# Optimization experiments

Measured on AMD Instinct MI355X. Metric: run time of the kernel, lower is better.

The kernel has to match this reference:

```python
"""Two layers of a hybrid decoder trunk with parallel head groups (Hymba-style).

Each layer applies two sandwich-normalised, adaLN-modulated sub-layers:
  1. token mixing: one combined input projection whose columns are split into
     (a) sliding-window GQA with learned per-head attention sinks and partial
         rotary (first quarter of each head dim), window 128, banded blocks;
     (b) a causal multi-scale pooling mixer (trailing means over 2/4/8/16
         positions minus the token, per-group linear map, per-channel scale);
     head-group outputs are concatenated and passed through one output projection.
  2. channel mixing: dense SwiGLU FFN.

Inputs:  x (BATCH, SEQ, D_MODEL) float32, c (BATCH, D_MODEL) float32,
         positions (BATCH, SEQ) int32, plus per-layer parameters stacked on a
         leading DEPTH axis.
Output:  (BATCH, SEQ, D_MODEL) residual stream after DEPTH layers.
"""
import jax, jax.numpy as jnp
from jax import lax
import numpy as np

D_MODEL = 1024
BATCH = 8
SEQ = 8192
DEPTH = 2

MIX_WIDTH = D_MODEL
ATTN_WIDTH = MIX_WIDTH // 2
POOL_WIDTH = MIX_WIDTH - ATTN_WIDTH
HEAD_DIM = 64
N_HEADS = ATTN_WIDTH // HEAD_DIM
N_KV_HEADS = 2
GROUP = N_HEADS // N_KV_HEADS
KV_WIDTH = N_KV_HEADS * HEAD_DIM
WINDOW = 128
BLOCK = 128
ROT_DIM = HEAD_DIM // 4
ROPE_THETA = 500000.0
POOL_WINDOWS = (2, 4, 8, 16)
N_POOL_GROUPS = len(POOL_WINDOWS)
POOL_GROUP_WIDTH = POOL_WIDTH // N_POOL_GROUPS
IN_WIDTH = ATTN_WIDTH + 2 * KV_WIDTH + POOL_WIDTH
D_FF = ((int(np.ceil(8 * D_MODEL / 3)) + 255) // 256) * 256
N_MOD = 6
EPS = 1e-6
NEG_INF = -1e30


def rms_norm(x, g):
    xf = x.astype(jnp.float32)
    y = xf * lax.rsqrt(jnp.mean(xf * xf, axis=-1, keepdims=True) + EPS)
    return (y * g.astype(jnp.float32)).astype(x.dtype)


def partial_rotary(t, positions):
    inv_freq = ROPE_THETA ** (-jnp.arange(0, ROT_DIM, 2, dtype=jnp.float32) / ROT_DIM)
    ang = positions.astype(jnp.float32)[:, :, None] * inv_freq
    cos = jnp.cos(ang)[:, :, None, :]
    sin = jnp.sin(ang)[:, :, None, :]
    tf = t.astype(jnp.float32)
    half = ROT_DIM // 2
    t1, t2, rest = tf[..., :half], tf[..., half:ROT_DIM], tf[..., ROT_DIM:]
    rot = jnp.concatenate([t1 * cos - t2 * sin, t2 * cos + t1 * sin, rest], axis=-1)
    return rot.astype(t.dtype)


def sliding_window_attention_with_sinks(q, k, v, sinks):
    B, S = q.shape[0], q.shape[1]
    nb = S // BLOCK
    qb = q.reshape(B, nb, BLOCK, N_KV_HEADS, GROUP, HEAD_DIM)
    kb = k.reshape(B, nb, BLOCK, N_KV_HEADS, HEAD_DIM)
    vb = v.reshape(B, nb, BLOCK, N_KV_HEADS, HEAD_DIM)
    pad = ((0, 0), (1, 0), (0, 0), (0, 0), (0, 0))
    k_cat = jnp.concatenate([jnp.pad(kb, pad)[:, :-1], kb], axis=2)
    v_cat = jnp.concatenate([jnp.pad(vb, pad)[:, :-1], vb], axis=2)
    scores = jnp.einsum("bnqkgd,bnskd->bnkgqs", qb, k_cat).astype(jnp.float32)
    scores = scores * (HEAD_DIM ** -0.5)
    qi = jnp.arange(BLOCK)[:, None]
    kj = jnp.arange(2 * BLOCK)[None, :]
    diff = qi + BLOCK - kj
    blk = jnp.arange(nb)[:, None, None]
    key_abs = blk * BLOCK + kj[None] - BLOCK
    valid = (diff[None] >= 0) & (diff[None] < WINDOW) & (key_abs >= 0)
    scores = jnp.where(valid[None, :, None, None], scores, NEG_INF)
    sink = jnp.broadcast_to(
        sinks.astype(jnp.float32).reshape(1, 1, N_KV_HEADS, GROUP, 1, 1),
        scores.shape[:-1] + (1,))
    probs = jax.nn.softmax(jnp.concatenate([scores, sink], axis=-1), axis=-1)[..., :-1]
    out = jnp.einsum("bnkgqs,bnskd->bnqkgd", probs.astype(v.dtype), v_cat)
    return out.reshape(B, S, N_HEADS * HEAD_DIM)


def causal_pool_mixer(u, pool_w, pool_scale):
    S = u.shape[1]
    t = jnp.arange(S, dtype=jnp.float32)[None, :, None]
    outs = []
    for gi, w in enumerate(POOL_WINDOWS):
        ug = u[..., gi * POOL_GROUP_WIDTH:(gi + 1) * POOL_GROUP_WIDTH].astype(jnp.float32)
        cs = jnp.pad(jnp.cumsum(ug, axis=1), ((0, 0), (1, 0), (0, 0)))
        upper = cs[:, 1:]
        lower = jnp.pad(cs, ((0, 0), (w - 1, 0), (0, 0)))[:, :S]
        count = jnp.minimum(t + 1.0, float(w))
        pooled = (upper - lower) / count - ug
        outs.append(jnp.einsum("bsc,cd->bsd", pooled.astype(u.dtype), pool_w[gi]))
    return jnp.concatenate(outs, axis=-1) * pool_scale


def setup_inputs(seed: int = 0) -> dict:
    key = jax.random.key(seed)
    ks = jax.random.split(key, 20)
    f32 = jnp.float32
    def nrm(k, shape, scale):
        return jax.random.normal(k, shape, f32) * scale
    x = jax.random.normal(ks[0], (BATCH, SEQ, D_MODEL), f32)
    c = jax.random.normal(ks[1], (BATCH, D_MODEL), f32)
    offsets = jax.random.randint(ks[2], (BATCH, 1), 0, 4096, dtype=jnp.int32)
    positions = (offsets + jnp.arange(SEQ, dtype=jnp.int32)[None, :]).astype(jnp.int32)
    return {
        "x": x,
        "c": c,
        "positions": positions,
        "ada_w": nrm(ks[3], (DEPTH, D_MODEL, N_MOD * D_MODEL), D_MODEL ** -0.5),
        "ada_b": nrm(ks[4], (DEPTH, N_MOD * D_MODEL), 0.02),
        "w_in": nrm(ks[5], (DEPTH, D_MODEL, IN_WIDTH), D_MODEL ** -0.5),
        "b_in": nrm(ks[6], (DEPTH, IN_WIDTH), 0.02),
        "sinks": nrm(ks[7], (DEPTH, N_HEADS), 1.0),
        "pool_w": nrm(ks[8], (DEPTH, N_POOL_GROUPS, POOL_GROUP_WIDTH, POOL_GROUP_WIDTH), POOL_GROUP_WIDTH ** -0.5),
        "pool_scale": 1.0 + nrm(ks[9], (DEPTH, POOL_WIDTH), 0.1),
        "w_out": nrm(ks[10], (DEPTH, MIX_WIDTH, D_MODEL), MIX_WIDTH ** -0.5),
        "w_gate": nrm(ks[11], (DEPTH, D_MODEL, D_FF), D_MODEL ** -0.5),
        "w_up": nrm(ks[12], (DEPTH, D_MODEL, D_FF), D_MODEL ** -0.5),
        "w_down": nrm(ks[13], (DEPTH, D_FF, D_MODEL), D_FF ** -0.5),
        "g_pre_mix": 1.0 + nrm(ks[14], (DEPTH, D_MODEL), 0.02),
        "g_post_mix": 1.0 + nrm(ks[15], (DEPTH, D_MODEL), 0.02),
        "g_pre_ffn": 1.0 + nrm(ks[16], (DEPTH, D_MODEL), 0.02),
        "g_post_ffn": 1.0 + nrm(ks[17], (DEPTH, D_MODEL), 0.02),
    }


def reference(x, c, positions, ada_w, ada_b, w_in, b_in, sinks, pool_w, pool_scale,
              w_out, w_gate, w_up, w_down, g_pre_mix, g_post_mix, g_pre_ffn, g_post_ffn):
    B, S = x.shape[0], x.shape[1]
    c_act = jax.nn.silu(c)
    for l in range(DEPTH):
        mod = c_act @ ada_w[l] + ada_b[l]
        shift_m, scale_m, gate_m, shift_f, scale_f, gate_f = [
            m[:, None, :] for m in jnp.split(mod, N_MOD, axis=-1)]

        h = rms_norm(x, g_pre_mix[l]) * (1.0 + scale_m) + shift_m
        proj = h @ w_in[l] + b_in[l]
        q, k, v, u = jnp.split(
            proj, [ATTN_WIDTH, ATTN_WIDTH + KV_WIDTH, ATTN_WIDTH + 2 * KV_WIDTH], axis=-1)
        q = partial_rotary(q.reshape(B, S, N_HEADS, HEAD_DIM), positions)
        k = partial_rotary(k.reshape(B, S, N_KV_HEADS, HEAD_DIM), positions)
        v = v.reshape(B, S, N_KV_HEADS, HEAD_DIM)
        attn_out = sliding_window_attention_with_sinks(q, k, v, sinks[l])
        pool_out = causal_pool_mixer(u, pool_w[l], pool_scale[l])
        mix = jnp.concatenate([attn_out, pool_out], axis=-1) @ w_out[l]
        x = x + gate_m * rms_norm(mix, g_post_mix[l])

        h = rms_norm(x, g_pre_ffn[l]) * (1.0 + scale_f) + shift_f
        f = (jax.nn.silu(h @ w_gate[l]) * (h @ w_up[l])) @ w_down[l]
        x = x + gate_f * rms_norm(f, g_post_ffn[l])
    return x
```

## Files before the change

### kernel.hip

```cpp
#include <hip/hip_runtime.h>
#include <hip/hip_cooperative_groups.h>
#include <cstdio>
#include <cstdint>
namespace cg = cooperative_groups;
#define LAS __attribute__((address_space(3)))
namespace pg8 {
#define PG8_LAS __attribute__((address_space(3)))
typedef unsigned short bf16_t;
typedef short bf16x8 __attribute__((ext_vector_type(8)));
typedef float f32x4 __attribute__((ext_vector_type(4)));
typedef unsigned u32x4 __attribute__((ext_vector_type(4)));
constexpr int BM = 256, BK = 64, HALF = 128, HTB = HALF * BK * 2  , STAGE_BYTES = 8 * HTB, NXCD = 8, WGM = 8;

__host__ __device__ __forceinline__ int lds_byte(int r, int c) { const int st = (r >> 4) * 2 + (c >> 5), rr = r & 15, cc = c & 31, ob = rr * 64 + cc * 2; return st * 1024 + (ob ^ (((ob >> 9) & 1) << 5)); }
__host__ __device__ __forceinline__ void stage_rc(int b, int& R, int& C) { const int st = b / 1024, sb = b % 1024, swz = sb ^ (((sb >> 9) & 1) << 5); R = (st >> 1) * 16 + swz / 64; C = (st & 1) * 32 + (swz % 64) / 2; }
__host__ __device__ __forceinline__ int perm32(int rho) { const int n = rho >> 4, i = rho & 15; return 8 * (i >> 2) + 4 * n + (i & 3); }

struct Unit { int pm, pn; };
struct Gemm { const bf16_t* A; const bf16_t* Bt; int M, N, K; };

struct StaticOrder {
    int nM, nN, nwg, G, c;
    __host__ __device__ void init(int M, int N, int G_, int c_) { nM = M / BM; nN = N / BM; nwg = nM * nN; G = G_; c = c_; }
    __host__ __device__ bool next(int i, Unit& u) const {
// ... 369 lines not shown
    __device__ __forceinline__ void done(const Unit&) const {}
};
}

__device__ __forceinline__ void transpose_item(const float* W, int K, int N, bf16* WT, int drow0, LAS float* scr, int k0, int n0, int lane, float wscale = 1.0f) {
#pragma unroll
    for (int ih = 0; ih < 32; ih += 16) {
        float tv[16];
#pragma unroll
        for (int i = 0; i < 16; ++i) tv[i] = __builtin_nontemporal_load(W + (size_t)(k0 + 2 * (ih + i) + (lane >> 5)) * N + n0 + (lane & 31));
#pragma unroll
        for (int i = 0; i < 16; ++i) scr[(2 * (ih + i) + (lane >> 5)) * 33 + (lane & 31)] = tv[i] * wscale;
    }
    asm volatile("s_waitcnt lgkmcnt(0)" ::: "memory");
    const int c = lane & 7;
#pragma unroll
    for (int j = 0; j < 4; ++j) { const int n = (lane >> 3) + 8 * j; const LAS float* s = scr + (8 * c) * 33 + n;
        v4u o; o.x = pk2(s[0 * 33], s[1 * 33]); o.y = pk2(s[2 * 33], s[3 * 33]); o.z = pk2(s[4 * 33], s[5 * 33]); o.w = pk2(s[6 * 33], s[7 * 33]);
        *(v4u*)(WT + (size_t)(drow0 + n) * K + k0 + 8 * c) = o; }
    asm volatile("s_waitcnt lgkmcnt(0)" ::: "memory");
}

__device__ __forceinline__ void prologue(const Args& a, LAS unsigned char* lds) {
    int tid_ = threadIdx.x; asm volatile("" : "+v"(tid_)); const int tid = tid_, lane = tid & 63, wave = tid >> 6;
    unsigned char* ws = a.ws;
    __syncthreads();
    {
        LAS float* sc = (LAS float*)lds;
        for (int i = tid; i < NB * DM; i += 512) { const float v = a.c[i]; sc[i] = v / (1.0f + __expf(-v)); }
        __syncthreads();
        float* modp = (float*)(ws + WS_MODP);
        for (int item = blockIdx.x; item < DEPTH * KCH * 12; item += gridDim.x) {
            const int l = item / (KCH * 12), r = item % (KCH * 12), kc = r / 12, cb = r % 12, n = cb * 512 + tid;
            constexpr int KPI = DM / KCH;
            const float* w = a.ada_w + ((size_t)l * DM + kc * KPI) * NMODW + n;
            float acc[8];
#pragma unroll
            for (int b = 0; b < 8; ++b) acc[b] = 0.f;
#pragma unroll 1
            for (int kh = 0; kh < KPI; kh += 16) {
                float wv[16];
#pragma unroll
                for (int k = 0; k < 16; ++k) wv[k] = __builtin_nontemporal_load(w + (size_t)(kh + k) * NMODW);
#pragma unroll
                for (int k = 0; k < 16; ++k) {
                    const LAS float* sp = sc + kc * KPI + kh + k;
#pragma unroll
                    for (int b = 0; b < 8; ++b) acc[b] += sp[b * DM] * wv[k];
                    if ((k & 3) == 3) asm volatile("" ::: "memory");
                }
            }
#pragma unroll
            for (int b = 0; b < 8; ++b) modp[((size_t)(l * KCH + kc) * 8 + b) * NMODW + n] = acc[b];
        }
        __syncthreads();
    }
    {
        float* cs = (float*)(ws + WS_CS);
        for (int idx = blockIdx.x * 512 + tid; idx < T * 8; idx += gridDim.x * 512) {
            const int row = idx >> 3, j = idx & 7;
            const double rev = (double)a.pos[row] * c_inv_freq[j] * 0.15915494309189535;
            const float fr = (float)(rev - floor(rev));
            cs[(size_t)row * 16 + j] = __builtin_amdgcn_cosf(fr);
            cs[(size_t)row * 16 + 8 + j] = __builtin_amdgcn_sinf(fr);
        }
    }
    {
        LAS float* scr = (LAS float*)(lds + wave * 16384);
        const int gw = blockIdx.x * 8 + wave, ngw = gridDim.x * 8;
        constexpr int I_IN = 16 * 40, I_OUT = 16 * 32, I_G = 16 * 88, I_D = 44 * 32, I_P = 4 * 8;
        constexpr int PER_L = I_IN + I_OUT + 2 * I_G + I_D + I_P;
        for (int it = gw; it < DEPTH * PER_L; it += ngw) {
            const int l = it / PER_L; int r = it % PER_L;
            unsigned char* wl = ws + WS_W + (size_t)l * W_LAYER;
            if (r < I_IN) { const int kb = r / 40, nb = r % 40; transpose_item(a.w_in + (size_t)l * DM * INW, DM, INW, (bf16*)(wl + W_IN), 32 * nb, scr, 64 * kb, 32 * nb, lane); continue; } r -= I_IN;
            if (r < I_OUT) { const int kb = r / 32, nb = r % 32; transpose_item(a.w_out + (size_t)l * DM * DM, DM, DM, (bf16*)(wl + W_OUT), 32 * nb, scr, 64 * kb, 32 * nb, lane); continue; } r -= I_OUT;
            if (r < 2 * I_G) { const int up = r >= I_G; if (up) r -= I_G; const int kb = r / 88, nb = r % 88, n0 = 32 * nb;
                transpose_item((up ? a.w_up : a.w_gate) + (size_t)l * DM * DFF, DM, DFF, (bf16*)(wl + W_GU), 256 * (n0 >> 7) + (n0 & 127) + (up ? 128 : 0), scr, 64 * kb, n0, lane, up ? -0.6931471805599453f : -1.4426950408889634f); continue; } r -= 2 * I_G;
            if (r < I_D) { const int kb = r / 32, nb = r % 32; transpose_item(a.w_down + (size_t)l * DFF * DM, DFF, DM, (bf16*)(wl + W_DN), 32 * nb, scr, 64 * kb, 32 * nb, lane); continue; } r -= I_D;
            { const int gi = r / 8, q = r % 8, kb = q / 4, nb = q % 4;
              transpose_item(a.pool_w + ((size_t)l * 4 + gi) * 128 * 128, 128, 128, (bf16*)(wl + W_PW) + (size_t)gi * 128 * 128, 32 * nb, scr, 64 * kb, 32 * nb, lane); }
        }
    }
}

__device__ __forceinline__ float mod_val(const Args& a, int l, int b, int idx, int col) {
    const float* modp = (const float*)(a.ws + WS_MODP);
    const int n = idx * DM + col;
    float s = a.ada_b[l * NMODW + n];
#pragma unroll
    for (int kc = 0; kc < KCH; ++kc) s += modp[((size_t)(l * KCH + kc) * 8 + b) * NMODW + n];
    return s;
}
__device__ __forceinline__ float mod_fin(const Args& a, int l, int b, int idx, int col) {
    return ((const float*)(a.ws + WS_MODF))[((size_t)(l * 8 + b)) * NMODW + idx * DM + col];
}
__device__ __forceinline__ void mod_finalize(const Args& a) {
    float* modf = (float*)(a.ws + WS_MODF);
    for (int i = blockIdx.x * 512 + threadIdx.x; i < DEPTH * 8 * NMODW; i += gridDim.x * 512) {
        const int l = i / (8 * NMODW), r = i % (8 * NMODW), b = r / NMODW, n = r % NMODW;
        modf[i] = mod_val(a, l, b, n / DM, n % DM);
    }
}
__device__ __forceinline__ void unpack8(const v4u w, float (&f)[8]) {
#pragma unroll
    for (int e = 0; e < 4; ++e) { f[2 * e] = bf_lo(w[e]); f[2 * e + 1] = bf_hi(w[e]); }
}
__device__ __forceinline__ v4u pack8(const float (&f)[8]) { return (v4u){pk2(f[0], f[1]), pk2(f[2], f[3]), pk2(f[4], f[5]), pk2(f[6], f[7])}; }
__device__ __forceinline__ void rowwise_phase(const Args& a, LAS unsigned char* lds, bool from_partials, bool has_y, bool has_h, bool xin_bf, int xout_mode,
        const void* xin, const bf16* y, float* xout, bf16* xoutb, bf16* hout,
        int l_y, int gate_idx, const float* g_post, int l_h, int shift_idx, int scale_idx, const float* g_pre) {
    int tid_ = threadIdx.x; asm volatile("" : "+v"(tid_)); const int tid = tid_, lane = tid & 63, wave = tid >> 6;
    LAS float* vec = (LAS float*)lds;
    for (int tile = blockIdx.x; tile < T / 256; tile += gridDim.x) {
        const int b = tile / (SEQ / 256);
        __syncthreads();
        for (int col = tid; col < DM; col += 512) {
            if (from_partials) {
                if (has_y) vec[col] = mod_val(a, l_y, b, gate_idx, col) * g_post[col];
                if (has_h) { vec[DM + col] = g_pre[col] * (1.0f + mod_val(a, l_h, b, scale_idx, col)); vec[2 * DM + col] = mod_val(a, l_h, b, shift_idx, col); }
            } else {
                if (has_y) vec[col] = mod_fin(a, l_y, b, gate_idx, col) * g_post[col];
                if (has_h) { vec[DM + col] = g_pre[col] * (1.0f + mod_fin(a, l_h, b, scale_idx, col)); vec[2 * DM + col] = mod_fin(a, l_h, b, shift_idx, col); }
            }
        }
        __syncthreads();
#pragma unroll 1
        for (int r = wave * 4; r < 256; r += 32) {
            float v[4][2][8]; v4u yv[4][2];
#pragma unroll
            for (int h = 0; h < 4; ++h)
#pragma unroll
                for (int j = 0; j < 2; ++j) { const size_t off = ((size_t)tile * 256 + r + h) * DM + 8 * lane + 512 * j;
                    if (xin_bf) unpack8(__builtin_nontemporal_load((const v4u*)((const bf16*)xin + off)), v[h][j]);
                    else { const f32x4 p0 = __builtin_nontemporal_load((const f32x4*)((const float*)xin + off)), p1 = __builtin_nontemporal_load((const f32x4*)((const float*)xin + off + 4));
                        v[h][j][0] = p0.x; v[h][j][1] = p0.y; v[h][j][2] = p0.z; v[h][j][3] = p0.w; v[h][j][4] = p1.x; v[h][j][5] = p1.y; v[h][j][6] = p1.z; v[h][j][7] = p1.w; }
                    yv[h][j] = has_y ? __builtin_nontemporal_load((const v4u*)(y + off)) : (v4u){0u, 0u, 0u, 0u}; }
            if (has_y) {
                float rstd[4];
#pragma unroll
                for (int h = 0; h < 4; ++h) { float ss = 0.f;
#pragma unroll
                    for (int j = 0; j < 2; ++j) { float yf[8]; unpack8(yv[h][j], yf);
#pragma unroll
                        for (int e = 0; e < 8; ++e) ss += yf[e] * yf[e]; }
                    rstd[h] = __builtin_amdgcn_rsqf(wave_sum(ss) * (1.0f / DM) + EPS); }
#pragma unroll
                for (int j = 0; j < 2; ++j) { const LAS float* gpp = vec + 8 * lane + 512 * j; const f32x4 g0 = *(const LAS f32x4*)gpp, g1 = *(const LAS f32x4*)(gpp + 4);
                    const float gp[8] = {g0.x, g0.y, g0.z, g0.w, g1.x, g1.y, g1.z, g1.w};
#pragma unroll
                    for (int h = 0; h < 4; ++h) { float yf[8]; unpack8(yv[h][j], yf);
#pragma unroll
                        for (int e = 0; e < 8; ++e) v[h][j][e] += gp[e] * (yf[e] * rstd[h]); } }
            }
            if (xout_mode == 1) {
#pragma unroll
                for (int h = 0; h < 4; ++h)
#pragma unroll
                    for (int j = 0; j < 2; ++j) { float* o = xout + ((size_t)tile * 256 + r + h) * DM + 8 * lane + 512 * j;
                        __builtin_nontemporal_store((f32x4){v[h][j][0], v[h][j][1], v[h][j][2], v[h][j][3]}, (f32x4*)o); __builtin_nontemporal_store((f32x4){v[h][j][4], v[h][j][5], v[h][j][6], v[h][j][7]}, (f32x4*)(o + 4)); }
            } else if (xout_mode == 2) {
#pragma unroll
                for (int h = 0; h < 4; ++h)
#pragma unroll
                    for (int j = 0; j < 2; ++j) { const v4u w = pack8(v[h][j]);
                        __builtin_nontemporal_store(w, (v4u*)(xoutb + ((size_t)tile * 256 + r + h) * DM + 8 * lane + 512 * j));
                        unpack8(w, v[h][j]); }
            }
            if (has_h) {
                float rstd[4];
#pragma unroll
                for (int h = 0; h < 4; ++h) { float ss = 0.f;
#pragma unroll
                    for (int j = 0; j < 2; ++j)
#pragma unroll
                        for (int e = 0; e < 8; ++e) ss += v[h][j][e] * v[h][j][e];
                    rstd[h] = __builtin_amdgcn_rsqf(wave_sum(ss) * (1.0f / DM) + EPS); }
#pragma unroll
                for (int j = 0; j < 2; ++j) { const LAS float* gsp = vec + DM + 8 * lane + 512 * j; const LAS float* shp = vec + 2 * DM + 8 * lane + 512 * j;
                    const f32x4 a0 = *(const LAS f32x4*)gsp, a1 = *(const LAS f32x4*)(gsp + 4), b0 = *(const LAS f32x4*)shp, b1 = *(const LAS f32x4*)(shp + 4);
                    const float gs[8] = {a0.x, a0.y, a0.z, a0.w, a1.x, a1.y, a1.z, a1.w}, sh[8] = {b0.x, b0.y, b0.z, b0.w, b1.x, b1.y, b1.z, b1.w};
#pragma unroll
                    for (int h = 0; h < 4; ++h) { float hv[8];
#pragma unroll
                        for (int e = 0; e < 8; ++e) hv[e] = v[h][j][e] * rstd[h] * gs[e] + sh[e];
                        *(v4u*)(hout + ((size_t)tile * 256 + r + h) * DM + 8 * lane + 512 * j) = pack8(hv); } }
            }
        }
    }
}

__device__ __forceinline__ void attn_phase(LAS unsigned char* lds, const bf16* PROJ, bf16* CONCAT, const float* sinks) {
    int tid_ = threadIdx.x; asm volatile("" : "+v"(tid_)); const int tid = tid_, lane = tid & 63, wave = tid >> 6, fr = lane & 15, fq = lane >> 4;
    LAS bf16* Ks = (LAS bf16*)lds;
    LAS bf16* Vt = (LAS bf16*)(lds + 36864);
    v4u kv[4], vv[4];
#define ATT_LOAD_KV(uu) do { const int kh_ = (uu) & 1, n_ = ((uu) >> 1) & 63, b_ = (uu) >> 7; const long rb_ = (long)b_ * SEQ + n_ * 128 - 128; \
        _Pragma("unroll") for (int i = 0; i < 4; ++i) { const int kj = lane + 64 * i; kv[i] = (v4u){0u, 0u, 0u, 0u}; vv[i] = (v4u){0u, 0u, 0u, 0u}; \
            if (n_ > 0 || kj >= 128) { const bf16* p = PROJ + (size_t)(rb_ + kj) * INW + kh_ * 64 + wave * 8; kv[i] = *(const v4u*)(p + 512); vv[i] = *(const v4u*)(p + 640); } } } while (0)
    if ((int)blockIdx.x < NB * 64 * 2) ATT_LOAD_KV((int)blockIdx.x);
    for (int u = blockIdx.x; u < NB * 64 * 2; u += gridDim.x) {
        const int kh = u & 1, n = (u >> 1) & 63, b = u >> 7;
        const int g = wave >> 1, h = kh * 4 + g;
        const size_t qrow0 = (size_t)b * SEQ + n * 128 + (wave & 1) * 64 + fr;
        bf16x8 qf[4][2];
#pragma unroll
        for (int i = 0; i < 4; ++i) { const bf16* qp = PROJ + (qrow0 + 16 * i) * INW + h * 64 + 8 * fq; qf[i][0] = __builtin_nontemporal_load((const bf16x8*)qp); qf[i][1] = __builtin_nontemporal_load((const bf16x8*)(qp + 32)); }
#pragma unroll
        for (int i = 0; i < 4; ++i) { const int kj = lane + 64 * i;
            *(LAS v4u*)(Ks + kj * 72 + wave * 8) = kv[i];
#pragma unroll
            for (int e = 0; e < 4; ++e) { Vt[(wave * 8 + 2 * e) * 272 + kj] = (bf16)(vv[i][e] & 0xffffu); Vt[(wave * 8 + 2 * e + 1) * 272 + kj] = (bf16)(vv[i][e] >> 16); } }
        __syncthreads();
        if (u + (int)gridDim.x < NB * 64 * 2) ATT_LOAD_KV(u + (int)gridDim.x);
        const float sink = sinks[h];
        const int firstblk = (n == 0);
#pragma unroll
        for (int p = 0; p < 2; ++p) {
            const int q16a = (wave & 1) * 4 + 2 * p, kt0 = q16a;
            f32x4 st[2][10];
#pragma unroll
            for (int t = 0; t < 10; ++t) {
                const LAS bf16* kp = Ks + (16 * (kt0 + t) + fr) * 72 + 8 * fq;
                const bf16x8 k0 = *(const LAS bf16x8*)kp, k1 = *(const LAS bf16x8*)(kp + 32);
#pragma unroll
                for (int x = 0; x < 2; ++x) {
                    if (x + 8 - t == 9 || x + 8 - t == -1) { st[x][t] = (f32x4){-1e30f, -1e30f, -1e30f, -1e30f}; continue; }
                    f32x4 acc = (f32x4){0.f, 0.f, 0.f, 0.f};
                    acc = __builtin_amdgcn_mfma_f32_16x16x32_bf16(k0, qf[2 * p + x][0], acc, 0, 0, 0);
                    acc = __builtin_amdgcn_mfma_f32_16x16x32_bf16(k1, qf[2 * p + x][1], acc, 0, 0, 0);
                    st[x][t] = acc;
                }
            }
            float inv[2];
#pragma unroll
            for (int x = 0; x < 2; ++x) {
                float mx = -1e30f;
#pragma unroll
                for (int t = 0; t < 10; ++t) {
                    const int D = x + 8 - t;
                    if (D == 9 || D == -1) continue;
                    const bool tile_off = firstblk && (kt0 + t < 8);
#pragma unroll
                    for (int r = 0; r < 4; ++r) { const int dl = fr - 4 * fq - r;
                        bool valid = !tile_off;
                        if (D == 8) valid = valid && (dl < 0);
                        if (D == 0) valid = valid && (dl >= 0);
                        const float sv = valid ? st[x][t][r] : -1e30f; st[x][t][r] = sv; mx = fmaxf(mx, sv); }
                }
                mx = fmaxf(mx, __shfl_xor(mx, 16)); mx = fmaxf(mx, __shfl_xor(mx, 32)); mx = fmaxf(mx, sink);
                const float mb = mx * LOG2E;
                float lsum = 0.f;
#pragma unroll
                for (int t = 0; t < 10; ++t) {
                    const int D = x + 8 - t;
                    if (D == 9 || D == -1) { st[x][t] = (f32x4){0.f, 0.f, 0.f, 0.f}; continue; }
#pragma unroll
                    for (int r = 0; r < 4; ++r) { const float pe = __builtin_amdgcn_exp2f(st[x][t][r] * LOG2E - mb); st[x][t][r] = pe; lsum += pe; }
                }
                lsum += __shfl_xor(lsum, 16); lsum += __shfl_xor(lsum, 32); lsum += __builtin_amdgcn_exp2f(sink * LOG2E - mb);
                inv[x] = 1.0f / lsum;
            }
            f32x4 ot[2][4];
#pragma unroll
            for (int x = 0; x < 2; ++x)
#pragma unroll
                for (int dt = 0; dt < 4; ++dt) ot[x][dt] = (f32x4){0.f, 0.f, 0.f, 0.f};
#pragma unroll
            for (int s2 = 0; s2 < 5; ++s2) {
                bf16x8 pf[2];
#pragma unroll
                for (int x = 0; x < 2; ++x) { v4u pw; pw.x = pk2(st[x][2 * s2][0], st[x][2 * s2][1]); pw.y = pk2(st[x][2 * s2][2], st[x][2 * s2][3]);
                    pw.z = pk2(st[x][2 * s2 + 1][0], st[x][2 * s2 + 1][1]); pw.w = pk2(st[x][2 * s2 + 1][2], st[x][2 * s2 + 1][3]); pf[x] = __builtin_bit_cast(bf16x8, pw); }
#pragma unroll
                for (int dt = 0; dt < 4; ++dt) {
                    const LAS bf16* vp = Vt + (16 * dt + fr) * 272 + 16 * (kt0 + 2 * s2) + 4 * fq;
                    const v2u lo = *(const LAS v2u*)vp, hi = *(const LAS v2u*)(vp + 16);
                    const bf16x8 vf = __builtin_bit_cast(bf16x8, (v4u){lo.x, lo.y, hi.x, hi.y});
#pragma unroll
                    for (int x = 0; x < 2; ++x) ot[x][dt] = __builtin_amdgcn_mfma_f32_16x16x32_bf16(vf, pf[x], ot[x][dt], 0, 0, 0);
                }
            }
#pragma unroll
            for (int x = 0; x < 2; ++x) {
                bf16* op = CONCAT + (qrow0 + 16 * (2 * p + x)) * DM + h * 64 + 4 * fq;
#pragma unroll
                for (int dt = 0; dt < 4; ++dt) *(v2u*)(op + 16 * dt) = (v2u){pk2(ot[x][dt][0] * inv[x], ot[x][dt][1] * inv[x]), pk2(ot[x][dt][2] * inv[x], ot[x][dt][3] * inv[x])};
            }
        }
        __syncthreads();
    }
#undef ATT_LOAD_KV
}

constexpr int PL_US = 136;
template <int W> __device__ __forceinline__ void pool_load(const bf16* PROJ, int gi, int tt, int lane, v4u (&raw)[8]) {
    const size_t t0 = (size_t)tt * 16; const int s0 = (int)(t0 & (SEQ - 1));
    const int ch = lane & 15, rs = lane >> 4;
#pragma unroll
    for (int i = 0; i < 8; ++i) { const int r = rs + 4 * i;
        raw[i] = (v4u){0u, 0u, 0u, 0u};
        if (4 * i + 3 >= 17 - W) { if (s0 - 16 + r >= 0) raw[i] = *(const v4u*)(PROJ + (t0 - 16 + r) * INW + 768 + gi * 128 + ch * 8); } }
}
template <int W> __device__ __forceinline__ void pool_compute(bf16* CONCAT, const LAS bf16* wl, LAS bf16* ust, const float* pscale, int gi, int tt, int lane, const v4u (&raw)[8]) {
    const int fr = lane & 15, fq = lane >> 4;
    const size_t t0 = (size_t)tt * 16; const int s0 = (int)(t0 & (SEQ - 1));
    {
        const int ch = lane & 15, rs = lane >> 4;
#pragma unroll
        for (int i = 0; i < 8; ++i) { const int r = rs + 4 * i; if (4 * i + 3 >= 17 - W) *(LAS v4u*)(ust + r * PL_US + ch * 8) = raw[i]; }
    }
    const int s = s0 + fr;
    const float invc = 1.0f / (float)((s + 1 < W) ? (s + 1) : W);
    bf16x8 pf[4];
#pragma unroll
    for (int ks = 0; ks < 4; ++ks) {
        const LAS bf16* up = ust + (16 + fr) * PL_US + 32 * ks + 8 * fq;
        float sum[8];
        const v4u cur = *(const LAS v4u*)up;
#pragma unroll
        for (int e = 0; e < 4; ++e) { sum[2 * e] = bf_lo(cur[e]); sum[2 * e + 1] = bf_hi(cur[e]); }
#pragma unroll
        for (int j = 1; j < W; ++j) { const v4u rw = *(const LAS v4u*)(up - j * PL_US);
#pragma unroll
            for (int e = 0; e < 4; ++e) { sum[2 * e] += bf_lo(rw[e]); sum[2 * e + 1] += bf_hi(rw[e]); } }
        v4u o;
#pragma unroll
        for (int e = 0; e < 4; ++e) o[e] = pk2(sum[2 * e] * invc - bf_lo(cur[e]), sum[2 * e + 1] * invc - bf_hi(cur[e]));
        pf[ks] = __builtin_bit_cast(bf16x8, o);
    }
    const size_t R = t0 + fr;
#pragma unroll
    for (int nt = 0; nt < 8; ++nt) {
        f32x4 acc = (f32x4){0.f, 0.f, 0.f, 0.f};
        const LAS bf16* wp = wl + (16 * nt + fr) * PL_US + 8 * fq;
#pragma unroll
        for (int ks = 0; ks < 4; ++ks) acc = __builtin_amdgcn_mfma_f32_16x16x32_bf16(*(const LAS bf16x8*)(wp + 32 * ks), pf[ks], acc, 0, 0, 0);
        const int d = gi * 128 + 16 * nt + 4 * fq;
        const f32x4 sc = *(const f32x4*)(pscale + d);
        *(v2u*)(CONCAT + R * DM + 512 + d) = (v2u){pk2(acc[0] * sc.x, acc[1] * sc.y), pk2(acc[2] * sc.z, acc[3] * sc.w)};
    }
}
template <int W> __device__ __forceinline__ void pool_group(const bf16* PROJ, bf16* CONCAT, const LAS bf16* wl, LAS bf16* ust, const float* pscale, int gi, int gw, int ngw, int lane) {
    v4u ra[8], rb[8];
    int tt = gw;
    if (tt < T / 16) pool_load<W>(PROJ, gi, tt, lane, ra);
    while (tt < T / 16) {
        const int tn = tt + ngw;
        if (tn < T / 16) pool_load<W>(PROJ, gi, tn, lane, rb);
        pool_compute<W>(CONCAT, wl, ust, pscale, gi, tt, lane, ra);
        tt = tn;
        if (tt >= T / 16) break;
        const int tn2 = tt + ngw;
        if (tn2 < T / 16) pool_load<W>(PROJ, gi, tn2, lane, ra);
        pool_compute<W>(CONCAT, wl, ust, pscale, gi, tt, lane, rb);
        tt = tn2;
    }
}
__device__ __forceinline__ void pool_phase(LAS unsigned char* lds, const bf16* PROJ, bf16* CONCAT, const bf16* PWT, const float* pscale) {
    int tid_ = threadIdx.x; asm volatile("" : "+v"(tid_)); const int tid = tid_, lane = tid & 63, wave = tid >> 6;
    LAS bf16* wl = (LAS bf16*)lds;
    LAS bf16* ust = (LAS bf16*)(lds + 36864 + wave * 8704);
    const int gw = blockIdx.x * 8 + wave, ngw = gridDim.x * 8;
#pragma unroll 1
    for (int gi = 0; gi < 4; ++gi) {
        __syncthreads();
        { const int row = tid >> 2, q = tid & 3; const bf16* src = PWT + ((size_t)gi * 128 + row) * 128 + q * 32;
#pragma unroll
          for (int e = 0; e < 4; ++e) *(LAS v4u*)(wl + row * PL_US + q * 32 + e * 8) = *(const v4u*)(src + e * 8); }
        __syncthreads();
        if (gi == 0) pool_group<2>(PROJ, CONCAT, wl, ust, pscale, gi, gw, ngw, lane);
        else if (gi == 1) pool_group<4>(PROJ, CONCAT, wl, ust, pscale, gi, gw, ngw, lane);
        else if (gi == 2) pool_group<8>(PROJ, CONCAT, wl, ust, pscale, gi, gw, ngw, lane);
        else pool_group<16>(PROJ, CONCAT, wl, ust, pscale, gi, gw, ngw, lane);
    }
    __syncthreads();
}

#ifndef REP_P
#define REP_P 1
#endif
#ifndef REP_G
#define REP_G 1
#endif
#ifndef REP_R
#define REP_R 1
#endif
#ifndef REP_G
#define REP_G 1
#endif
#ifndef REP_IN
#define REP_IN REP_G
#endif
#ifndef REP_GU
#define REP_GU REP_G
#endif
#ifndef REP_DN
#define REP_DN REP_G
#endif
#ifndef REP_PL
#define REP_PL 1
#endif
#ifndef REP_A
#define REP_A 1
#endif
__global__ void __launch_bounds__(512, 2) fwd_kernel(Args a) {
    extern __shared__ __attribute__((aligned(16))) unsigned char lds_raw[];
    cg::grid_group grid = cg::this_grid();
    LAS unsigned char* lds = (LAS unsigned char*)lds_raw;
    unsigned char* ws = a.ws;
    bf16* H = (bf16*)(ws + WS_H); bf16* MIX = (bf16*)(ws + WS_MIX); bf16* PROJ = (bf16*)(ws + WS_PROJ);
    bf16* CONCAT = (bf16*)(ws + WS_CONCAT); bf16* ACT = (bf16*)(ws + WS_ACT);
    const float* cs = (const float*)(ws + WS_CS); bf16* XA = (bf16*)(ws + WS_XA); bf16* XB = (bf16*)(ws + WS_XB);
    volatile LAS unsigned* MISC = (volatile LAS unsigned*)(lds + RING_BYTES + 64);
    if (threadIdx.x == 0) { MISC[0] = 0u; MISC[1] = 0u; }
    __syncthreads();
    XcdBarrier bar = xcd_barrier_post((unsigned*)ws, MISC);
#define SEAM() xcd_barrier(bar)

    for (int rep = 0; rep < REP_P; ++rep) prologue(a, lds);
    if (a.ws == nullptr) grid.sync();
    SEAM();
    for (int rep = 0; rep < REP_R; ++rep) rowwise_phase(a, lds, true, false, true, false, 2, a.x, nullptr, nullptr, XB, H, 0, 0, nullptr, 0, 0, 1, a.g_pre_mix);
    mod_finalize(a);
    SEAM();
#pragma unroll 1
    for (int l = 0; l < DEPTH; ++l) {
        unsigned char* wl = ws + WS_W + (size_t)l * W_LAYER;
        for (int rep = 0; rep < REP_IN; ++rep) {
            pg8::Gemm g{H, (const bf16*)(wl + W_IN), T, INW, DM}; pg8::StaticOrder S; S.init(T, INW, gridDim.x, blockIdx.x);
            pg8::EpiInProj E{PROJ, a.b_in + l * INW, cs};
            pg8::gemm_phase<pg8::EpiInProj, pg8::StaticOrder, true, true>(lds, g, S, E);
        }
        SEAM();
        for (int rep = 0; rep < REP_A; ++rep) attn_phase(lds, PROJ, CONCAT, a.sinks + l * 8);
        for (int rep = 0; rep < REP_PL; ++rep) pool_phase(lds, PROJ, CONCAT, (const bf16*)(wl + W_PW), a.pool_scale + l * 512);
        SEAM();
        for (int rep = 0; rep < REP_G; ++rep) {
            pg8::Gemm g{CONCAT, (const bf16*)(wl + W_OUT), T, DM, DM}; pg8::StaticOrder S; S.init(T, DM, gridDim.x, blockIdx.x);
            pg8::EpiBf16<0> E{MIX, DM, nullptr, 0, 0, 1.f};
            pg8::gemm_phase<pg8::EpiBf16<0>, pg8::StaticOrder, true, true>(lds, g, S, E);
        }
        SEAM();
        for (int rep = 0; rep < REP_R; ++rep) rowwise_phase(a, lds, false, true, true, true, 2, XB, MIX, nullptr, XA, H, l, 2, a.g_post_mix + l * DM, l, 3, 4, a.g_pre_ffn + l * DM);
        SEAM();
#if defined(PROBE_HOT)
#pragma unroll 1
        for (int rep = 0; rep < 2; ++rep) {
            pg8::Gemm g{H, (const bf16*)(wl + W_GU), T, 2 * DFF, rep == 0 ? PROBE_HOT_K : DM}; pg8::DualOrder S; S.so.init(T, 2 * DFF, gridDim.x, blockIdx.x); S.c = blockIdx.x; S.rounds = 22; S.hot = (rep == 0);
            pg8::EpiSwiGLU E{rep == 0 ? MIX : ACT};
            pg8::gemm_phase<pg8::EpiSwiGLU, pg8::DualOrder, true, true>(lds, g, S, E);
            if (rep == 0) SEAM();
        }
#else
        for (int rep = 0; rep < REP_GU; ++rep) {
            pg8::Gemm g{H, (const bf16*)(wl + W_GU), T, 2 * DFF, DM}; pg8::StaticOrder S; S.init(T, 2 * DFF, gridDim.x, blockIdx.x);
            pg8::EpiSwiGLU E{ACT};
            pg8::gemm_phase<pg8::EpiSwiGLU, pg8::StaticOrder, true, true>(lds, g, S, E);
        }
#endif
        SEAM();
        for (int rep = 0; rep < REP_DN; ++rep) {
            pg8::Gemm g{ACT, (const bf16*)(wl + W_DN), T, DM, DFF}; pg8::StaticOrder S; S.init(T, DM, gridDim.x, blockIdx.x);
            pg8::EpiBf16<0> E{MIX, DM, nullptr, 0, 0, 1.f};
            pg8::gemm_phase<pg8::EpiBf16<0>, pg8::StaticOrder, true, true>(lds, g, S, E);
        }
        SEAM();
        const bool more = (l + 1 < DEPTH);
        for (int rep = 0; rep < REP_R; ++rep) rowwise_phase(a, lds, false, true, more, true, more ? 2 : 1, XA, MIX, a.out, XB, H, l, 5, a.g_post_ffn + l * DM, l + 1, 0, 1, a.g_pre_mix + (more ? (l + 1) * DM : 0));
        if (more) SEAM();
    }
}

extern "C" void kernel_launch(void* const* d_in, const int* in_sizes, int n_in, void* d_out, int out_size, void* d_ws, size_t ws_size, hipStream_t stream) {
    static int grid_blocks = 0;
    if (grid_blocks == 0) {
        if (n_in != 18 || out_size != T * DM || ws_size < WS_END) { fprintf(stderr, "kernel_launch: unexpected shapes (n_in %d, out %d, ws %zu)\n", n_in, out_size, ws_size); grid_blocks = -1; return; }
        int dev = 0, cus = 0, per_cu = 0;
        hipGetDevice(&dev);
        hipDeviceGetAttribute(&cus, hipDeviceAttributeMultiprocessorCount, dev);
        if (hipFuncSetAttribute((const void*)fwd_kernel, hipFuncAttributeMaxDynamicSharedMemorySize, LDS_BYTES) != hipSuccess) { fprintf(stderr, "kernel_launch: hipFuncSetAttribute failed\n"); grid_blocks = -1; return; }
        if (hipOccupancyMaxActiveBlocksPerMultiprocessor(&per_cu, (const void*)fwd_kernel, 512, LDS_BYTES) != hipSuccess || per_cu < 1) { fprintf(stderr, "kernel_launch: occupancy query gave %d\n", per_cu); per_cu = 1; }
        (void)hipGetLastError();
        grid_blocks = cus * per_cu;
    }
    if (grid_blocks < 0) return;
    if (hipMemsetAsync(d_ws, 0, 65536, stream) != hipSuccess) { fprintf(stderr, "kernel_launch: memset failed\n"); return; }
    Args a{};
    a.x = (const float*)d_in[0]; a.c = (const float*)d_in[1]; a.pos = (const int*)d_in[2]; a.ada_w = (const float*)d_in[3]; a.ada_b = (const float*)d_in[4];
    a.w_in = (const float*)d_in[5]; a.b_in = (const float*)d_in[6]; a.sinks = (const float*)d_in[7]; a.pool_w = (const float*)d_in[8]; a.pool_scale = (const float*)d_in[9];
    a.w_out = (const float*)d_in[10]; a.w_gate = (const float*)d_in[11]; a.w_up = (const float*)d_in[12]; a.w_down = (const float*)d_in[13];
    a.g_pre_mix = (const float*)d_in[14]; a.g_post_mix = (const float*)d_in[15]; a.g_pre_ffn = (const float*)d_in[16]; a.g_post_ffn = (const float*)d_in[17];
    a.out = (float*)d_out; a.ws = (unsigned char*)d_ws;
    void* args[] = {&a};
    hipError_t e = hipLaunchCooperativeKernel((const void*)fwd_kernel, dim3(grid_blocks), dim3(512), args, LDS_BYTES, stream);
    if (e != hipSuccess) fprintf(stderr, "cooperative launch failed: %s (grid %d)\n", hipGetErrorString(e), grid_blocks);
}
```

Before: 3.255 ms.

## Compute causal pooling window sums with banded MFMA instead of scalar loops

Replaces the per-lane scalar accumulation of trailing-window sums in the pool mixer with MFMA products against a banded 0/1 matrix that also subtracts the current token. Staged activations are read via LDS transpose loads, and the weight operand K-ordering is permuted to match. Unused staging rows are zeroed once so the band matmul reads defined data. This removes many LDS reads and FP adds for large windows, but adds MFMA work and changes rounding, because the sum minus count times the token is now taken before scaling by 1/count.

```diff
diff --git a/kernel.hip b/kernel.hip
--- a/kernel.hip
+++ b/kernel.hip
@@ -695,6 +695,8 @@
         raw[i] = (v4u){0u, 0u, 0u, 0u};
         if (4 * i + 3 >= 17 - W) { if (s0 - 16 + r >= 0) raw[i] = *(const v4u*)(PROJ + (t0 - 16 + r) * INW + 768 + gi * 128 + ch * 8); } }
 }
+typedef short v4i16_t __attribute__((ext_vector_type(4)));
+__device__ __forceinline__ v2u lds_tr(const LAS bf16* p) { return __builtin_bit_cast(v2u, __builtin_amdgcn_ds_read_tr16_b64_v4i16((LAS v4i16_t*)p)); }
 template <int W> __device__ __forceinline__ void pool_compute(bf16* CONCAT, const LAS bf16* wl, LAS bf16* ust, const float* pscale, int gi, int tt, int lane, const v4u (&raw)[8]) {
     const int fr = lane & 15, fq = lane >> 4;
     const size_t t0 = (size_t)tt * 16; const int s0 = (int)(t0 & (SEQ - 1));
@@ -704,31 +706,35 @@
         for (int i = 0; i < 8; ++i) { const int r = rs + 4 * i; if (4 * i + 3 >= 17 - W) *(LAS v4u*)(ust + r * PL_US + ch * 8) = raw[i]; }
     }
     const int s = s0 + fr;
-    const float invc = 1.0f / (float)((s + 1 < W) ? (s + 1) : W);
+    const int cnt = (s + 1 < W) ? (s + 1) : W;
+    const float invc = 1.0f / (float)cnt;
+    bf16x8 band;
+    { float bv[8];
+#pragma unroll
+      for (int j = 0; j < 8; ++j) { const int rel = 8 * fq + j - 16 - fr;
+          bv[j] = ((rel > -W && rel <= 0) ? 1.0f : 0.0f) - ((rel == 0) ? (float)cnt : 0.0f); }
+      band = __builtin_bit_cast(bf16x8, (v4u){pk2(bv[0], bv[1]), pk2(bv[2], bv[3]), pk2(bv[4], bv[5]), pk2(bv[6], bv[7])}); }
+    f32x4 pl[8];
+    const LAS bf16* trp = ust + (8 * fq + ((lane & 15) >> 2)) * PL_US + 4 * (lane & 3);
+#pragma unroll
+    for (int a = 0; a < 8; ++a) {
+        const v2u lo = lds_tr(trp + 16 * a), hi = lds_tr(trp + 4 * PL_US + 16 * a);
+        const bf16x8 ua = __builtin_bit_cast(bf16x8, (v4u){lo.x, lo.y, hi.x, hi.y});
+        pl[a] = __builtin_amdgcn_mfma_f32_16x16x32_bf16(ua, band, (f32x4){0.f, 0.f, 0.f, 0.f}, 0, 0, 0);
+    }
     bf16x8 pf[4];
 #pragma unroll
-    for (int ks = 0; ks < 4; ++ks) {
-        const LAS bf16* up = ust + (16 + fr) * PL_US + 32 * ks + 8 * fq;
-        float sum[8];
-        const v4u cur = *(const LAS v4u*)up;
-#pragma unroll
-        for (int e = 0; e < 4; ++e) { sum[2 * e] = bf_lo(cur[e]); sum[2 * e + 1] = bf_hi(cur[e]); }
-#pragma unroll
-        for (int j = 1; j < W; ++j) { const v4u rw = *(const LAS v4u*)(up - j * PL_US);
-#pragma unroll
-            for (int e = 0; e < 4; ++e) { sum[2 * e] += bf_lo(rw[e]); sum[2 * e + 1] += bf_hi(rw[e]); } }
-        v4u o;
-#pragma unroll
-        for (int e = 0; e < 4; ++e) o[e] = pk2(sum[2 * e] * invc - bf_lo(cur[e]), sum[2 * e + 1] * invc - bf_hi(cur[e]));
-        pf[ks] = __builtin_bit_cast(bf16x8, o);
-    }
+    for (int ks = 0; ks < 4; ++ks)
+        pf[ks] = __builtin_bit_cast(bf16x8, (v4u){pk2(pl[2 * ks][0] * invc, pl[2 * ks][1] * invc), pk2(pl[2 * ks][2] * invc, pl[2 * ks][3] * invc),
+                                                  pk2(pl[2 * ks + 1][0] * invc, pl[2 * ks + 1][1] * invc), pk2(pl[2 * ks + 1][2] * invc, pl[2 * ks + 1][3] * invc)});
     const size_t R = t0 + fr;
 #pragma unroll
     for (int nt = 0; nt < 8; ++nt) {
         f32x4 acc = (f32x4){0.f, 0.f, 0.f, 0.f};
-        const LAS bf16* wp = wl + (16 * nt + fr) * PL_US + 8 * fq;
-#pragma unroll
-        for (int ks = 0; ks < 4; ++ks) acc = __builtin_amdgcn_mfma_f32_16x16x32_bf16(*(const LAS bf16x8*)(wp + 32 * ks), pf[ks], acc, 0, 0, 0);
+        const LAS bf16* wp = wl + (16 * nt + fr) * PL_US + 4 * fq;
+#pragma unroll
+        for (int ks = 0; ks < 4; ++ks) { const v2u lo = *(const LAS v2u*)(wp + 32 * ks), hi = *(const LAS v2u*)(wp + 32 * ks + 16);
+            acc = __builtin_amdgcn_mfma_f32_16x16x32_bf16(__builtin_bit_cast(bf16x8, (v4u){lo.x, lo.y, hi.x, hi.y}), pf[ks], acc, 0, 0, 0); }
         const int d = gi * 128 + 16 * nt + 4 * fq;
         const f32x4 sc = *(const f32x4*)(pscale + d);
         *(v2u*)(CONCAT + R * DM + 512 + d) = (v2u){pk2(acc[0] * sc.x, acc[1] * sc.y), pk2(acc[2] * sc.z, acc[3] * sc.w)};
@@ -736,6 +742,11 @@
 }
 template <int W> __device__ __forceinline__ void pool_group(const bf16* PROJ, bf16* CONCAT, const LAS bf16* wl, LAS bf16* ust, const float* pscale, int gi, int gw, int ngw, int lane) {
     v4u ra[8], rb[8];
+    {
+        const int ch = lane & 15, rs = lane >> 4;
+#pragma unroll
+        for (int i = 0; i < 8; ++i) if (!(4 * i + 3 >= 17 - W)) *(LAS v4u*)(ust + (rs + 4 * i) * PL_US + ch * 8) = (v4u){0u, 0u, 0u, 0u};
+    }
     int tt = gw;
     if (tt < T / 16) pool_load<W>(PROJ, gi, tt, lane, ra);
     while (tt < T / 16) {
```

Measured after the change: 3.254 ms. Within noise of the previous version (-0.0%).
